# Kernel tuning notes

Measured on AMD Instinct MI355X. Metric: run time of the kernel, lower is better.

The kernel has to match this reference:

```python
"""Two layers of a hybrid streaming encoder with parallel head groups (Hymba-style), run for two request groups with the same weights.

Each layer: h = h + W_out( concat[ mixer_A(xn), mixer_B(xn) ] ), where xn = RMSNorm(h) and one combined input projection W_in feeds both mixers.
  mixer A (short gated convolution, 1024 channels): y_A = B * conv3_causal(C * X) * silu(Z_A)
  mixer B (gated DeltaNet, 8 heads x 128): causal conv4 + SiLU on q/k/v, L2-normalised q/k, beta = sigmoid(.),
    per-head decay g = -exp(A_log) * softplus(a + dt_bias); S_t = exp(g_t) (I - beta_t k_t k_t^T) S_{t-1} + beta_t k_t v_t^T,
    o_t = S_t^T q_t (exact chunked WY form), then RMSNorm(o) * w * silu(Z_B).
16 learned meta tokens are prepended to each new stream (group i) and dropped from the output; final RMSNorm.

Inputs:
  x_prompt       (BATCH, SEQ, D_MODEL)          first frames of new streams (positions 0..SEQ-1)
  x_sample       (DEC_BATCH, DEC_SEQ, D_MODEL)  next frames of running streams (positions PAST_LEN..)
  state_conv_a   (DEPTH, DEC_BATCH, 2, 1024)    last 2 conv-input rows (C*X) of mixer A
  state_conv_qkv (DEPTH, DEC_BATCH, 3, 3072)    last 3 pre-conv q|k|v rows of mixer B
  state_delta    (DEPTH, DEC_BATCH, 8, 128, 128) gated-delta state S (key dim x value dim)
  weights: meta_tokens (16, D), norm_w (DEPTH, D), w_in (DEPTH, D, 8208), conv_a_w (DEPTH, 3, 1024),
    conv_qkv_w (DEPTH, 4, 3072), a_log (DEPTH, 8), dt_bias (DEPTH, 8), o_norm_w (DEPTH, 128),
    w_out (DEPTH, 2048, D), final_norm_w (D,)
Output tuple:
  (y_prompt (BATCH, SEQ, D_MODEL), y_sample (DEC_BATCH, DEC_SEQ, D_MODEL),
   prompt_conv_a (DEPTH, BATCH, 2, 1024), prompt_conv_qkv (DEPTH, BATCH, 3, 3072), prompt_delta (DEPTH, BATCH, 8, 128, 128),
   sample_conv_a (DEPTH, DEC_BATCH, 2, 1024), sample_conv_qkv (DEPTH, DEC_BATCH, 3, 3072), sample_delta (DEPTH, DEC_BATCH, 8, 128, 128))
"""
import math
import jax, jax.numpy as jnp
from jax import lax
import numpy as np

D_MODEL = 2048
BATCH = 4
SEQ = 8192
DEPTH = 2
DEC_BATCH = 8
DEC_SEQ = 64

CHUNK = 64
N_META = 16
D_CONV_BR = 1024
CONV_A_W = 3
N_HEADS = 8
HEAD_DIM = 128
D_DELTA = N_HEADS * HEAD_DIM
D_QKV = 3 * D_DELTA
CONV_QKV_W = 4
D_MIX = D_CONV_BR + D_DELTA
PROJ_SIZES = (D_CONV_BR, D_CONV_BR, D_CONV_BR, D_CONV_BR, D_QKV, D_DELTA, N_HEADS, N_HEADS)
D_PROJ = sum(PROJ_SIZES)
PROJ_CUTS = [int(c) for c in np.cumsum(PROJ_SIZES)[:-1]]
EPS = 1e-6


def _rmsnorm(x, w):
    xf = x.astype(jnp.float32)
    y = xf * lax.rsqrt(jnp.mean(xf * xf, axis=-1, keepdims=True) + EPS) * w.astype(jnp.float32)
    return y.astype(x.dtype)


def _l2norm(x):
    return x * lax.rsqrt(jnp.sum(x * x, axis=-1, keepdims=True) + EPS)


def _causal_conv(u_full, w):
    width = w.shape[0]
    l = u_full.shape[1] - width + 1
    out = u_full[:, 0:l] * w[0]
    for j in range(1, width):
        out = out + u_full[:, j:j + l] * w[j]
    return out


def _gdn_chunked(q, k, v, g, beta, s0, chunk):
    """Exact gated delta rule in chunked WY form.
    q, k: (B, L, H, DK) (q pre-scaled), v: (B, L, H, DV), g, beta: (B, L, H), s0: (B, H, DK, DV); L % chunk == 0.
    Returns final state (B, H, DK, DV) and outputs (B, L, H, DV)."""
    b, l, h, _ = q.shape
    n = l // chunk

    def blk(t):
        t = t.reshape((b, n, chunk, h) + t.shape[3:])
        return jnp.moveaxis(t, (1, 3), (0, 2))

    qc, kc, vc, bc = blk(q), blk(k), blk(v), blk(beta)
    gc = jnp.cumsum(blk(g), axis=-1)
    idx = jnp.arange(chunk)
    causal = idx[:, None] >= idx[None, :]
    strict = idx[:, None] > idx[None, :]
    decay = jnp.exp(jnp.where(causal, gc[..., :, None] - gc[..., None, :], -jnp.inf))
    kk = jnp.einsum('nbhid,nbhjd->nbhij', kc * bc[..., None], kc) * decay
    eye = jnp.eye(chunk, dtype=kk.dtype)
    a_mat = jnp.where(strict, kk, 0.0) + eye
    t_mat = lax.linalg.triangular_solve(a_mat, jnp.broadcast_to(eye, a_mat.shape),
                                        left_side=True, lower=True, unit_diagonal=True)
    u = jnp.einsum('nbhij,nbhjd->nbhid', t_mat, vc * bc[..., None])
    w = jnp.einsum('nbhij,nbhjd->nbhid', t_mat, kc * (bc * jnp.exp(gc))[..., None])
    qk = jnp.einsum('nbhid,nbhjd->nbhij', qc, kc) * decay

    def step(s, inp):
        q_i, k_i, u_i, w_i, g_i, qk_i = inp
        v_new = u_i - jnp.einsum('bhcd,bhde->bhce', w_i, s)
        o = (jnp.einsum('bhcd,bhde->bhce', q_i * jnp.exp(g_i)[..., None], s)
             + jnp.einsum('bhij,bhje->bhie', qk_i, v_new))
        g_last = g_i[..., -1]
        s = (s * jnp.exp(g_last)[..., None, None]
             + jnp.einsum('bhcd,bhce->bhde', k_i * jnp.exp(g_last[..., None] - g_i)[..., None], v_new))
        return s, o

    s_fin, o = lax.scan(step, s0, (qc, kc, u, w, gc, qk))
    o = jnp.moveaxis(o, (0, 2), (1, 3)).reshape(b, l, h, v.shape[-1])
    return s_fin, o


def _layer(h, conv_a_prev, conv_qkv_prev, s_prev, n_meta,
           norm_w, w_in, conv_a_w, conv_qkv_w, a_log, dt_bias, o_norm_w, w_out):
    dt = h.dtype
    f32 = jnp.float32
    b, l, _ = h.shape
    xn = _rmsnorm(h, norm_w)
    proj = jnp.einsum('bld,dp->blp', xn, w_in)
    a_b, a_c, a_x, a_z, qkv, z_b, b_logit, a_logit = jnp.split(proj, PROJ_CUTS, axis=-1)

    u_full = jnp.concatenate([conv_a_prev.astype(dt), a_c * a_x], axis=1)
    y_a = a_b * _causal_conv(u_full, conv_a_w) * jax.nn.silu(a_z)
    new_conv_a = u_full[:, -(CONV_A_W - 1):]

    qkv_full = jnp.concatenate([conv_qkv_prev.astype(dt), qkv], axis=1)
    new_conv_qkv = qkv_full[:, -(CONV_QKV_W - 1):]
    qkv_c = jax.nn.silu(_causal_conv(qkv_full, conv_qkv_w)).astype(f32)
    q, k, v = jnp.split(qkv_c, 3, axis=-1)
    q = _l2norm(q.reshape(b, l, N_HEADS, HEAD_DIM)) * (HEAD_DIM ** -0.5)
    k = _l2norm(k.reshape(b, l, N_HEADS, HEAD_DIM))
    v = v.reshape(b, l, N_HEADS, HEAD_DIM)
    beta = jax.nn.sigmoid(b_logit.astype(f32))
    g = -jnp.exp(a_log.astype(f32)) * jax.nn.softplus(a_logit.astype(f32) + dt_bias.astype(f32))
    s = s_prev.astype(f32)
    if n_meta > 0:
        s, o_meta = _gdn_chunked(q[:, :n_meta], k[:, :n_meta], v[:, :n_meta],
                                 g[:, :n_meta], beta[:, :n_meta], s, n_meta)
        s, o_rest = _gdn_chunked(q[:, n_meta:], k[:, n_meta:], v[:, n_meta:],
                                 g[:, n_meta:], beta[:, n_meta:], s, CHUNK)
        o = jnp.concatenate([o_meta, o_rest], axis=1)
    else:
        s, o = _gdn_chunked(q, k, v, g, beta, s, min(l, CHUNK))
    o = _rmsnorm(o, o_norm_w) * jax.nn.silu(z_b.astype(f32).reshape(b, l, N_HEADS, HEAD_DIM))
    y_b = o.reshape(b, l, D_DELTA).astype(dt)

    y = jnp.einsum('blm,md->bld', jnp.concatenate([y_a, y_b], axis=-1), w_out)
    return h + y, new_conv_a, new_conv_qkv, s.astype(dt)


def setup_inputs(seed: int = 0) -> dict:
    key = jax.random.key(seed)
    ks = jax.random.split(key, 16)
    f32 = jnp.float32
    nrm = jax.random.normal
    x_prompt = nrm(ks[0], (BATCH, SEQ, D_MODEL), f32)
    x_sample = nrm(ks[1], (DEC_BATCH, DEC_SEQ, D_MODEL), f32)
    state_conv_a = nrm(ks[2], (DEPTH, DEC_BATCH, CONV_A_W - 1, D_CONV_BR), f32)
    state_conv_qkv = nrm(ks[3], (DEPTH, DEC_BATCH, CONV_QKV_W - 1, D_QKV), f32)
    state_delta = 0.1 * nrm(ks[4], (DEPTH, DEC_BATCH, N_HEADS, HEAD_DIM, HEAD_DIM), f32)
    meta_tokens = nrm(ks[5], (N_META, D_MODEL), f32)
    norm_w = 1.0 + 0.02 * nrm(ks[6], (DEPTH, D_MODEL), f32)
    w_in = nrm(ks[7], (DEPTH, D_MODEL, D_PROJ), f32) * (D_MODEL ** -0.5)
    conv_a_w = nrm(ks[8], (DEPTH, CONV_A_W, D_CONV_BR), f32) * (CONV_A_W ** -0.5)
    conv_qkv_w = nrm(ks[9], (DEPTH, CONV_QKV_W, D_QKV), f32) * (CONV_QKV_W ** -0.5)
    a_log = jnp.log(jax.random.uniform(ks[10], (DEPTH, N_HEADS), f32, 1.0, 16.0))
    dt0 = jnp.exp(jax.random.uniform(ks[11], (DEPTH, N_HEADS), f32, math.log(1e-3), math.log(1e-1)))
    dt_bias = dt0 + jnp.log(-jnp.expm1(-dt0))
    o_norm_w = 1.0 + 0.02 * nrm(ks[12], (DEPTH, HEAD_DIM), f32)
    w_out = nrm(ks[13], (DEPTH, D_MIX, D_MODEL), f32) * (D_MIX ** -0.5)
    final_norm_w = 1.0 + 0.02 * nrm(ks[14], (D_MODEL,), f32)
    return {"x_prompt": x_prompt, "x_sample": x_sample,
            "state_conv_a": state_conv_a, "state_conv_qkv": state_conv_qkv, "state_delta": state_delta,
            "meta_tokens": meta_tokens, "norm_w": norm_w, "w_in": w_in, "conv_a_w": conv_a_w,
            "conv_qkv_w": conv_qkv_w, "a_log": a_log, "dt_bias": dt_bias, "o_norm_w": o_norm_w,
            "w_out": w_out, "final_norm_w": final_norm_w}


def reference(x_prompt, x_sample, state_conv_a, state_conv_qkv, state_delta,
              meta_tokens, norm_w, w_in, conv_a_w, conv_qkv_w, a_log, dt_bias, o_norm_w,
              w_out, final_norm_w):
    dt = x_prompt.dtype
    b = x_prompt.shape[0]
    meta = jnp.broadcast_to(meta_tokens.astype(dt)[None], (b, N_META, D_MODEL))
    hp = jnp.concatenate([meta, x_prompt], axis=1)
    hs = x_sample
    zero_a = jnp.zeros((b, CONV_A_W - 1, D_CONV_BR), dt)
    zero_qkv = jnp.zeros((b, CONV_QKV_W - 1, D_QKV), dt)
    zero_s = jnp.zeros((b, N_HEADS, HEAD_DIM, HEAD_DIM), jnp.float32)
    p_a, p_qkv, p_s, s_a, s_qkv, s_s = [], [], [], [], [], []
    for layer in range(DEPTH):
        wts = (norm_w[layer], w_in[layer], conv_a_w[layer], conv_qkv_w[layer],
               a_log[layer], dt_bias[layer], o_norm_w[layer], w_out[layer])
        hp, ca, cq, st = _layer(hp, zero_a, zero_qkv, zero_s, N_META, *wts)
        p_a.append(ca); p_qkv.append(cq); p_s.append(st)
        hs, ca, cq, st = _layer(hs, state_conv_a[layer], state_conv_qkv[layer], state_delta[layer], 0, *wts)
        s_a.append(ca); s_qkv.append(cq); s_s.append(st)
    y_prompt = _rmsnorm(hp[:, N_META:], final_norm_w)
    y_sample = _rmsnorm(hs, final_norm_w)
    return (y_prompt, y_sample, jnp.stack(p_a), jnp.stack(p_qkv), jnp.stack(p_s),
            jnp.stack(s_a), jnp.stack(s_qkv), jnp.stack(s_s))
```

## Files before the change

### kernel.hip

```cpp
#include <hip/hip_runtime.h>
#include <hip/hip_bf16.h>
#include <hip/hip_cooperative_groups.h>
#include <cstdio>
namespace cg = cooperative_groups;

typedef unsigned short u16;
using bf16x8 = __attribute__((ext_vector_type(8))) short;
using f32x4 = __attribute__((ext_vector_type(4))) float;

constexpr int DM = 2048;
constexpr int NP = 8208;
constexpr int NPP = 8448;
constexpr int TP = 8208;
constexpr int ROWS_P = 4 * TP;
constexpr int ROWS = ROWS_P + 512;
constexpr int ROWSP = 33536;
constexpr int NCHUNK = 524;
constexpr int NITEM = NCHUNK * 8;
constexpr float EPS = 1e-6f;

constexpr long OFF_WTIN = 0;
constexpr long OFF_WTOUT = OFF_WTIN + 2L * NPP * DM * 2;
constexpr long OFF_HB = OFF_WTOUT + 2L * DM * DM * 2;
constexpr long OFF_PROJ = OFF_HB + (long)ROWSP * DM * 2;
constexpr long OFF_YMIX = OFF_PROJ + (long)ROWS * NP * 2;
constexpr long OFF_SUMSQ = OFF_YMIX + (long)ROWSP * DM * 2;
constexpr long OFF_EGL = OFF_SUMSQ + 3L * ROWSP * 4;
constexpr long OFF_QK = OFF_EGL + 16896;
constexpr long OFF_UT = OFF_QK + (long)NITEM * 4096 * 2;
constexpr long WS_END = OFF_UT + (long)NITEM * 8192 * 2;
constexpr long OOFF_W = 0;
constexpr long OOFF_QG = OOFF_W + (long)NITEM * 8192 * 2;
constexpr long OOFF_KPT = OOFF_QG + (long)NITEM * 8192 * 2;
constexpr long YS_OFF = 67108864L;
constexpr long PCA_OFF = YS_OFF + 1048576L;
constexpr long PCQ_OFF = PCA_OFF + 16384L;
constexpr long PD_OFF = PCQ_OFF + 73728L;
constexpr long SCA_OFF = PD_OFF + 1048576L;
constexpr long SCQ_OFF = SCA_OFF + 32768L;
constexpr long SD_OFF = SCQ_OFF + 147456L;

struct Params {
  const float *xp, *xs, *sca, *scq, *sdel, *meta, *normw, *win, *cvaw, *cvqw, *alog, *dtb, *onw, *wout, *fnw;
  float* out;
  unsigned char* ws;
};

typedef __bf16 bf16x2_t __attribute__((ext_vector_type(2)));
typedef float f32x2_t __attribute__((ext_vector_type(2)));
__device__ __forceinline__ unsigned pack2(float a, float b) {
#if defined(__HIP_DEVICE_COMPILE__)
  f32x2_t v = {a, b};
  return __builtin_bit_cast(unsigned, __builtin_convertvector(v, bf16x2_t));
#else
  return 0u;
#endif
}
__device__ __forceinline__ u16 f2bf(float f) { return (u16)(pack2(f, 0.f) & 0xffffu); }
__device__ __forceinline__ int opaque_tid() { int t; asm volatile("v_mov_b32 %0, %1" : "=v"(t) : "v"((int)threadIdx.x)); return t; }
__device__ __forceinline__ float bf2f(u16 h) { return __uint_as_float(((unsigned)h) << 16); }
__device__ __forceinline__ uint2 pack4(float a, float b, float c, float d) { return make_uint2(pack2(a, b), pack2(c, d)); }
__device__ __forceinline__ void unpack4(uint2 v, float* o) {
  o[0] = __uint_as_float(v.x << 16); o[1] = __uint_as_float(v.x & 0xffff0000u);
  o[2] = __uint_as_float(v.y << 16); o[3] = __uint_as_float(v.y & 0xffff0000u);
}
__device__ __forceinline__ void unpack8(uint4 v, float* o) {
  o[0] = __uint_as_float(v.x << 16); o[1] = __uint_as_float(v.x & 0xffff0000u);
  o[2] = __uint_as_float(v.y << 16); o[3] = __uint_as_float(v.y & 0xffff0000u);
  o[4] = __uint_as_float(v.z << 16); o[5] = __uint_as_float(v.z & 0xffff0000u);
  o[6] = __uint_as_float(v.w << 16); o[7] = __uint_as_float(v.w & 0xffff0000u);
}
__device__ __forceinline__ float silu_f(float x) { return x * __frcp_rn(1.f + __expf(-x)); }
__device__ __forceinline__ f32x4 mfma16(bf16x8 a, bf16x8 b, f32x4 c) {
  return __builtin_amdgcn_mfma_f32_16x16x32_bf16(a, b, c, 0, 0, 0);
}
__device__ __forceinline__ bf16x8 ldfrag(const u16* base, int stride, int row, int k) {
  return *reinterpret_cast<const bf16x8*>(base + row * stride + k);
}

__device__ __forceinline__ void l2_touch(const void* ptr) {
  (void)ptr;
}
__device__ __forceinline__ unsigned touch_ld(const void* ptr) { return *reinterpret_cast<const unsigned*>(ptr); }
__device__ __forceinline__ void touch_use(unsigned& acc, unsigned v) { asm volatile("v_add_u32 %0, %0, %1" : "+v"(acc) : "v"(v)); }

__device__ __forceinline__ f32x4 mm16(const float* X, int xr, int xc, const float* Y, int yr, int yc, int kn, int fr, int fq) {
  f32x4 c = {0.f, 0.f, 0.f, 0.f};
  for (int k0 = 0; k0 < kn; k0 += 4) {
    const float a = X[(xr + fr) * 68 + xc + k0 + fq];
    const float b = Y[(yr + k0 + fq) * 68 + yc + fr];
    c = __builtin_amdgcn_mfma_f32_16x16x4f32(a, b, c, 0, 0, 0);
  }
  return c;
}

__device__ __forceinline__ void transpose_tiles(const float* __restrict__ src, u16* __restrict__ dst, const float* __restrict__ scale,
                                                int nsrc, int ntile_n, unsigned char* smem) {
  float* tile = (float*)smem;
  const int tid = opaque_tid();
  const int ntiles = 32 * ntile_n;
  for (int t = blockIdx.x; t < ntiles; t += gridDim.x) {
    const int kt = t & 31, nt = t >> 5;
    const int k0 = kt * 64, n0 = nt * 64;
    {
      const int nl = tid & 63, kb = tid >> 6;
#pragma unroll
      for (int it = 0; it < 8; ++it) {
        const int kl = kb + it * 8;
        const int n = n0 + nl;
        float v = 0.f;
        if (n < nsrc) v = src[(long)(k0 + kl) * nsrc + n] * (scale ? scale[k0 + kl] : 1.f);
        tile[kl * 65 + nl] = v;
      }
// ... 167 lines not shown
                                                                acc[ai][bj][m][n][2] * rs, acc[ai][bj][m][n][3] * rs);
              }
          }
        }
    } else {
      u16* hb = (u16*)(p.ws + OFF_HB);
      float* sumsq = (float*)(p.ws + OFF_SUMSQ) + (long)(EPI == 2 ? 1 : 2) * ROWSP;
#pragma unroll
      for (int bj = 0; bj < 2; ++bj)
#pragma unroll
        for (int n = 0; n < 2; ++n) {
          const int tok = ecol + bj * HALF + wc * 32 + n * 16 + fr;
          float* dst = nullptr;
          if (EPI == 3) {
            if (tok < ROWS_P) {
              const int b = tok / TP, t = tok - b * TP;
              if (t >= 16) dst = p.out + ((long)b * 8192 + (t - 16)) * DM;
            } else if (tok < ROWS) {
              dst = p.out + YS_OFF + (long)(tok - ROWS_P) * DM;
            }
          }
          u16* hrow = hb + (long)tok * DM;
          float rsum = 0.f;
#pragma unroll
          for (int ai = 0; ai < 2; ++ai)
#pragma unroll
            for (int m = 0; m < 4; ++m) {
              const int n0 = erow + ai * HALF + wr * 64 + m * 16 + fq * 4;
              float r4[4];
              unpack4(*reinterpret_cast<const uint2*>(hrow + n0), r4);
              float v[4];
#pragma unroll
              for (int j = 0; j < 4; ++j) { v[j] = acc[ai][bj][m][n][j] + r4[j]; rsum += v[j] * v[j]; }
              if (EPI == 2) *reinterpret_cast<uint2*>(hrow + n0) = pack4(v[0], v[1], v[2], v[3]);
              else if (dst) *reinterpret_cast<float4*>(dst + n0) = make_float4(v[0], v[1], v[2], v[3]);
            }
          rsum += __shfl_xor(rsum, 16); rsum += __shfl_xor(rsum, 32);
          if (fq == 0) atomicAdd(&sumsq[tok], rsum);
        }
    }
  }
  __syncthreads();
#undef TILE_RC
#undef SA
#undef SB
#undef OA
#undef OB
#undef STAGE
#undef LDA
#undef LDB
#undef MMA
}

__device__ __forceinline__ void chunk_geom(int cid, int& row0, int& nvalid, int& prevmode, int& sidx, bool& lastc) {
  if (cid < 516) {
    const int s = cid / 129, c = cid - s * 129;
    sidx = s; lastc = (c == 128);
    if (c == 0) { row0 = s * TP; nvalid = 16; prevmode = 0; }
    else { row0 = s * TP + 16 + (c - 1) * 64; nvalid = 64; prevmode = 1; }
  } else {
    sidx = cid - 516; row0 = ROWS_P + sidx * 64; nvalid = 64; prevmode = 2; lastc = true;
  }
}

__device__ __forceinline__ long item_slot(int cid, int h) {
  if (cid < 516) { const int s = cid / 129, c = cid - s * 129; return (long)((s * 8 + h) * 129 + c); }
  return (long)(4128 + (cid - 516) * 8 + h);
}

__device__ __forceinline__ void chunk_prep(const Params& p, int layer, int item, unsigned char* smem) {
  const int tid = opaque_tid() & 511, wv = __builtin_amdgcn_readfirstlane(tid >> 6), lane = tid & 63, fr = lane & 15, fq = lane >> 4;
  const int cid = item >> 3, h = item & 7;
  int row0, nvalid, prevmode, sidx; bool lastc;
  chunk_geom(cid, row0, nvalid, prevmode, sidx, lastc);
  u16* sKB = (u16*)smem;
  u16* sK = sKB + 64 * 136;
  u16* sQ = sK + 64 * 136;
  u16* sVBT = sQ + 64 * 136;
  u16* sKBGT = sVBT + 128 * 72;
  u16* sT = sKBGT + 128 * 72;
  float* sA = (float*)(sT + 64 * 72);
  float* sBeta = sA + 64 * 68;
  float* sGc = sBeta + 64;
  float* sTf = (float*)smem;
  float* sY = sTf + 64 * 68;
  int zoff;
  asm volatile("v_mov_b32 %0, 0" : "=v"(zoff));
  const u16* proj = (const u16*)(p.ws + OFF_PROJ);
  const long slot = item_slot(cid, h);
  u16* Wd = (u16*)((unsigned char*)p.out) + slot * 24576;
  u16* QG = Wd + 8192;
  u16* KPT = Wd + 16384;
  u16* UTd = (u16*)(p.ws + OFF_QK) + slot * 12288;
  u16* QKd = UTd + 8192;
  float* EGL = (float*)(p.ws + OFF_EGL);

  unsigned tch = 0;
  {
    const int nitem = item + gridDim.x;
    if (nitem < NITEM) {
      int nrow0, nnv, npm, nsi; bool nl;
      chunk_geom(nitem >> 3, nrow0, nnv, npm, nsi, nl);
      const int nh = nitem & 7;
      if (tid < 402) {
        const int r = tid / 6, m6 = tid - r * 6;
        tch = touch_ld(proj + (long)(nrow0 - 3 + r) * NP + 4096 + (m6 >> 1) * 1024 + nh * 128 + (m6 & 1) * 64);
      } else if (tid >= 448) {
        tch = touch_ld(proj + (long)(nrow0 + (tid - 448)) * NP + 8192 + nh);
      }
    }
  }
  if (wv == 0) {
    float beta = 0.f, g = 0.f;
    if (lane < nvalid) {
      const long rb = (long)(row0 + lane) * NP;
      const float bl = bf2f(proj[rb + 8192 + h]);
      const float al = bf2f(proj[rb + 8200 + h]) + p.dtb[layer * 8 + h];
      beta = 1.f / (1.f + expf(-bl));
      const float sp = (al > 20.f) ? al : log1pf(expf(al));
      g = -expf(p.alog[layer * 8 + h]) * sp;
    }
    float gc = g;
#pragma unroll
    for (int o = 1; o < 64; o <<= 1) { const float t = __shfl_up(gc, o); if (lane >= o) gc += t; }
    sBeta[lane] = beta; sGc[lane] = gc;
  }

  const int rg = tid >> 5, cg = tid & 31, i0 = rg * 4, d0 = cg * 4;
  float qv[4][4], kv[4][4], vv[4][4];
#pragma unroll
  for (int mat = 0; mat < 3; ++mat) {
    const int ch = mat * 1024 + h * 128 + d0;
    const int colbase = 4096 + ch;
    float xr[7][4];
#pragma unroll
    for (int a = 0; a < 7; ++a) {
      const int ri = i0 - 3 + a;
      if (ri >= 0 || prevmode == 1) {
        uint2 raw = *reinterpret_cast<const uint2*>(proj + (long)(row0 + ri) * NP + colbase);
        unpack4(raw, xr[a]);
      } else if (prevmode == 2) {
        const float4 v = *reinterpret_cast<const float4*>(p.scq + ((long)(layer * 8 + sidx) * 3 + (3 + ri)) * 3072 + ch);
        xr[a][0] = v.x; xr[a][1] = v.y; xr[a][2] = v.z; xr[a][3] = v.w;
      } else {
        xr[a][0] = xr[a][1] = xr[a][2] = xr[a][3] = 0.f;
      }
    }
    if (lastc && rg == 15) {
      float* dst = p.out + (prevmode == 2 ? SCQ_OFF + (long)(layer * 8 + sidx) * 3 * 3072 : PCQ_OFF + (long)(layer * 4 + sidx) * 3 * 3072) + ch;
#pragma unroll
      for (int a = 4; a < 7; ++a)
        *reinterpret_cast<float4*>(dst + (a - 4) * 3072) = make_float4(xr[a][0], xr[a][1], xr[a][2], xr[a][3]);
    }
    float cw[4][4];
#pragma unroll
    for (int j = 0; j < 4; ++j) {
      const float4 v = *reinterpret_cast<const float4*>(p.cvqw + (long)(layer * 4 + j) * 3072 + ch);
      cw[j][0] = v.x; cw[j][1] = v.y; cw[j][2] = v.z; cw[j][3] = v.w;
    }
#pragma unroll
    for (int ii = 0; ii < 4; ++ii)
#pragma unroll
      for (int e = 0; e < 4; ++e) {
        float o = 0.f;
#pragma unroll
        for (int j = 0; j < 4; ++j) o += cw[j][e] * xr[ii + j][e];
        o = silu_f(o);
        if (mat == 0) qv[ii][e] = o; else if (mat == 1) kv[ii][e] = o; else vv[ii][e] = o;
      }
  }
#pragma unroll
  for (int ii = 0; ii < 4; ++ii) {
    float sq = 0.f, sk = 0.f;
#pragma unroll
    for (int e = 0; e < 4; ++e) { sq += qv[ii][e] * qv[ii][e]; sk += kv[ii][e] * kv[ii][e]; }
#pragma unroll
    for (int o = 1; o < 32; o <<= 1) { sq += __shfl_xor(sq, o); sk += __shfl_xor(sk, o); }
    const float rq = rsqrtf(sq + EPS) * 0.08838834764831845f, rk = rsqrtf(sk + EPS);
    const bool valid = (i0 + ii) < nvalid;
#pragma unroll
    for (int e = 0; e < 4; ++e) {
      qv[ii][e] = valid ? qv[ii][e] * rq : 0.f;
      kv[ii][e] = valid ? kv[ii][e] * rk : 0.f;
      vv[ii][e] = valid ? vv[ii][e] : 0.f;
    }
  }
  __syncthreads();
  float beta[4], gcv[4];
#pragma unroll
  for (int ii = 0; ii < 4; ++ii) { beta[ii] = sBeta[i0 + ii]; gcv[ii] = sGc[i0 + ii]; }
  const float glast = sGc[63];
  if (tid == 0) EGL[slot] = expf(glast);

#pragma unroll
  for (int ii = 0; ii < 4; ++ii) {
    const int i = i0 + ii;
    const float b = beta[ii], eg = __expf(gcv[ii]);
    *reinterpret_cast<uint2*>(sKB + i * 136 + d0) = pack4(kv[ii][0] * b, kv[ii][1] * b, kv[ii][2] * b, kv[ii][3] * b);
    *reinterpret_cast<uint2*>(sK + i * 136 + d0) = pack4(kv[ii][0], kv[ii][1], kv[ii][2], kv[ii][3]);
    *reinterpret_cast<uint2*>(sQ + i * 136 + d0) = pack4(qv[ii][0], qv[ii][1], qv[ii][2], qv[ii][3]);
    *reinterpret_cast<uint2*>(QG + i * 128 + d0) = pack4(qv[ii][0] * eg, qv[ii][1] * eg, qv[ii][2] * eg, qv[ii][3] * eg);
  }
  {
    float bg[4], kd[4];
#pragma unroll
    for (int ii = 0; ii < 4; ++ii) { bg[ii] = beta[ii] * __expf(gcv[ii]); kd[ii] = __expf(glast - gcv[ii]); }
#pragma unroll
    for (int e = 0; e < 4; ++e) {
      const int d = d0 + e;
      *reinterpret_cast<uint2*>(sVBT + d * 72 + i0) = pack4(vv[0][e] * beta[0], vv[1][e] * beta[1], vv[2][e] * beta[2], vv[3][e] * beta[3]);
      *reinterpret_cast<uint2*>(sKBGT + d * 72 + i0) = pack4(kv[0][e] * bg[0], kv[1][e] * bg[1], kv[2][e] * bg[2], kv[3][e] * bg[3]);
      *reinterpret_cast<uint2*>(KPT + d * 64 + i0) = pack4(kv[0][e] * kd[0], kv[1][e] * kd[1], kv[2][e] * kd[2], kv[3][e] * kd[3]);
    }
  }
  __syncthreads();
  {
    const int ib = wv >> 1;
#pragma unroll
    for (int jj = 0; jj < 2; ++jj) {
      const int jb = (wv & 1) * 2 + jj;
      f32x4 c = {0.f, 0.f, 0.f, 0.f}, c2 = {0.f, 0.f, 0.f, 0.f};
#pragma unroll
      for (int kk = 0; kk < 4; ++kk) {
        const bf16x8 a = ldfrag(sKB, 136, ib * 16 + fr, kk * 32 + fq * 8);
        const bf16x8 b = ldfrag(sK, 136, jb * 16 + fr, kk * 32 + fq * 8);
        c = mfma16(a, b, c);
        const bf16x8 b2 = ldfrag(sQ, 136, ib * 16 + fr, kk * 32 + fq * 8);
        c2 = mfma16(b, b2, c2);
      }
      {
        const int j = jb * 16 + fr;
        const float gj = sGc[j];
#pragma unroll
        for (int r = 0; r < 4; ++r) {
          const int i = ib * 16 + fq * 4 + r;
          sA[i * 68 + j] = (i > j) ? c[r] * __expf(sGc[i] - gj) : 0.f;
        }
      }
      {
        const int i = ib * 16 + fr;
        const float gi = sGc[i];
        float o[4];
#pragma unroll
        for (int r = 0; r < 4; ++r) {
          const int j = jb * 16 + fq * 4 + r;
          o[r] = (i >= j) ? c2[r] * __expf(gi - sGc[j]) : 0.f;
        }
        *reinterpret_cast<uint2*>(QKd + i * 64 + jb * 16 + fq * 4) = pack4(o[0], o[1], o[2], o[3]);
      }
    }
  }
  __syncthreads();
  {
    for (int e = tid; e < 64 * 68; e += 512) sTf[e] = 0.f;
    __syncthreads();
    if (wv < 4 && lane < 16) {
      const float* Ab = sA + (wv * 16) * 68 + wv * 16 + zoff;
      float t[16], ac[16], an[16];
      t[0] = (lane == 0) ? 1.f : 0.f;
      sTf[(wv * 16) * 68 + wv * 16 + lane] = t[0];
      ac[0] = Ab[68];
#pragma unroll
      for (int i = 1; i < 16; ++i) {
        if (i + 1 < 16) {
#pragma unroll
          for (int j = 0; j <= i; ++j) an[j] = Ab[(i + 1) * 68 + j];
        }
        float a = (lane == i) ? 1.f : 0.f;
#pragma unroll
        for (int j = 0; j < i; ++j) a -= ac[j] * t[j];
        t[i] = a;
        sTf[(wv * 16 + i) * 68 + wv * 16 + lane] = a;
        if (i + 1 < 16) {
#pragma unroll
          for (int j = 0; j <= i; ++j) ac[j] = an[j];
        }
        __builtin_amdgcn_sched_barrier(0);
      }
    }
    __syncthreads();
    if (wv < 2) {
      const int o = wv * 32;
      const f32x4 c = mm16(sA, o + 16, o, sTf, o, o, 16, fr, fq);
#pragma unroll
      for (int r = 0; r < 4; ++r) sY[(o + 16 + fq * 4 + r) * 68 + o + fr] = c[r];
    }
    __syncthreads();
    if (wv < 2) {
      const int o = wv * 32;
      const f32x4 c = mm16(sTf, o + 16, o + 16, sY, o + 16, o, 16, fr, fq);
#pragma unroll
      for (int r = 0; r < 4; ++r) sTf[(o + 16 + fq * 4 + r) * 68 + o + fr] = -c[r];
    }
    __syncthreads();
    if (wv < 4) {
      const int bi = wv >> 1, bj = wv & 1;
      const f32x4 c = mm16(sA, 32 + bi * 16, 0, sTf, 0, bj * 16, 32, fr, fq);
#pragma unroll
      for (int r = 0; r < 4; ++r) sY[(32 + bi * 16 + fq * 4 + r) * 68 + bj * 16 + fr] = c[r];
    }
    __syncthreads();
    if (wv < 4) {
      const int bi = wv >> 1, bj = wv & 1;
      const f32x4 c = mm16(sTf, 32 + bi * 16, 32, sY, 32, bj * 16, 32, fr, fq);
#pragma unroll
      for (int r = 0; r < 4; ++r) sTf[(32 + bi * 16 + fq * 4 + r) * 68 + bj * 16 + fr] = -c[r];
    }
    __syncthreads();
    {
      const int i = tid >> 3, j0 = (tid & 7) * 8;
      float v[8];
#pragma unroll
      for (int e = 0; e < 8; ++e) v[e] = sTf[i * 68 + j0 + e];
      uint4 o;
      o.x = pack2(v[0], v[1]); o.y = pack2(v[2], v[3]); o.z = pack2(v[4], v[5]); o.w = pack2(v[6], v[7]);
      *reinterpret_cast<uint4*>(sT + i * 72 + j0) = o;
    }
  }
  __syncthreads();
  {
    const int ib = wv >> 1;
#pragma unroll
    for (int x = 0; x < 4; ++x) {
      const int dvb = (wv & 1) * 4 + x;
      f32x4 c = {0.f, 0.f, 0.f, 0.f};
#pragma unroll
      for (int kk = 0; kk < 2; ++kk)
        c = mfma16(ldfrag(sT, 72, ib * 16 + fr, kk * 32 + fq * 8), ldfrag(sVBT, 72, dvb * 16 + fr, kk * 32 + fq * 8), c);
      *reinterpret_cast<uint2*>(UTd + (dvb * 16 + fr) * 64 + ib * 16 + fq * 4) = pack4(c[0], c[1], c[2], c[3]);
    }
#pragma unroll
    for (int ib2 = 0; ib2 < 4; ++ib2) {
      f32x4 c = {0.f, 0.f, 0.f, 0.f};
#pragma unroll
      for (int kk = 0; kk < 2; ++kk)
        c = mfma16(ldfrag(sKBGT, 72, wv * 16 + fr, kk * 32 + fq * 8), ldfrag(sT, 72, ib2 * 16 + fr, kk * 32 + fq * 8), c);
      *reinterpret_cast<uint2*>(Wd + (ib2 * 16 + fr) * 128 + wv * 16 + fq * 4) = pack4(c[0], c[1], c[2], c[3]);
    }
  }
  __syncthreads();
  {
    unsigned tacc = 0;
    touch_use(tacc, tch);
    if (tacc == 0x9e3779b9u) ((volatile float*)EGL)[NITEM + 9] = 1.f;
  }
}

__device__ __forceinline__ void gdn_scan(const Params& p, int layer, int widx, unsigned char* smem) {
  const int tid = opaque_tid() & 511, wv = __builtin_amdgcn_readfirstlane(tid >> 6), lane = tid & 63, fr = lane & 15, fq = lane >> 4;
  const bool is_prompt = widx < 128;
  int s, h, sl, nsteps, cid0;
  if (is_prompt) { s = widx >> 5; h = (widx >> 2) & 7; sl = widx & 3; nsteps = 129; cid0 = s * 129; }
  else { const int j = widx - 128; s = j >> 5; h = (j >> 2) & 7; sl = j & 3; nsteps = 1; cid0 = 516 + s; }
  const int dv0 = sl * 32;
  u16* sST = (u16*)smem;
  u16* sVT = sST + 32 * 136;
  u16* sO = sVT + 32 * 72;
  const u16* R1g = (const u16*)((const unsigned char*)p.out);
  const u16* R2g = (const u16*)(p.ws + OFF_QK);
  const float* EGL = (const float*)(p.ws + OFF_EGL);
  const long slot0 = item_slot(cid0, h);
  const int rowbase = is_prompt ? s * TP : ROWS_P + s * 64;
  u16* ymix = (u16*)(p.ws + OFF_YMIX);

  f32x4 accS[2];
#pragma unroll
  for (int nb = 0; nb < 2; ++nb) {
    if (is_prompt) { accS[nb][0] = 0.f; accS[nb][1] = 0.f; accS[nb][2] = 0.f; accS[nb][3] = 0.f; }
    else {
      const float4 v = *reinterpret_cast<const float4*>(p.sdel + ((long)(layer * 8 + s) * 8 + h) * 16384 + (wv * 16 + fr) * 128 + dv0 + nb * 16 + fq * 4);
      accS[nb][0] = v.x; accS[nb][1] = v.y; accS[nb][2] = v.z; accS[nb][3] = v.w;
    }
#pragma unroll
    for (int r = 0; r < 4; ++r) sST[(nb * 16 + fq * 4 + r) * 136 + wv * 16 + fr] = f2bf(accS[nb][r]);
  }
  __syncthreads();
  const int part = wv >> 2;
  const int ib = wv & 3;
  int zoff;
  asm volatile("v_mov_b32 %0, 0" : "=v"(zoff));
#define LDS_BAR() asm volatile("s_waitcnt lgkmcnt(0)\n\ts_barrier" ::: "memory")
#define SCAN_LOAD(IT, F, G, KPF, UU0, UU1, EG) do { \
    const u16* R1p = R1g + (IT) * 24576; const u16* R2p = R2g + (IT) * 12288; \
    _Pragma("unroll") for (int kk = 0; kk < 2; ++kk) \
      KPF[kk] = *reinterpret_cast<const bf16x8*>(R1p + 16384 + (wv * 16 + fr) * 64 + kk * 32 + fq * 8); \
    EG = EGL[(IT) + zoff]; \
    { const u16* Fp = R1p + part * 8192;     \
      _Pragma("unroll") for (int kk = 0; kk < 4; ++kk) \
        F[kk] = *reinterpret_cast<const bf16x8*>(Fp + (ib * 16 + fr) * 128 + kk * 32 + fq * 8); } \
    if (part == 0) { \
      UU0 = *reinterpret_cast<const uint2*>(R2p + (dv0 + fr) * 64 + ib * 16 + fq * 4); \
      UU1 = *reinterpret_cast<const uint2*>(R2p + (dv0 + 16 + fr) * 64 + ib * 16 + fq * 4); \
    } else { \
      _Pragma("unroll") for (int kk = 0; kk < 2; ++kk) \
        G[kk] = *reinterpret_cast<const bf16x8*>(R2p + 8192 + (ib * 16 + fr) * 64 + kk * 32 + fq * 8); } } while (0)
#define SCAN_FLUSH(PROW0, PNV) do { \
    if (tid < 256) { const int i_ = tid >> 2, sg_ = tid & 3; \
      if (i_ < (PNV)) *reinterpret_cast<uint4*>(ymix + (long)((PROW0) + i_) * DM + 1024 + h * 128 + dv0 + sg_ * 8) = \
          *reinterpret_cast<const uint4*>(sO + i_ * 40 + sg_ * 8); } } while (0)
#define SCAN_STEP(STEP, F, G, KPF, UU0, UU1, EGLV, FN, GN, KPFN, UU0N, UU1N, EGLN) do { \
    const int row0 = (is_prompt && (STEP) > 0) ? rowbase + 16 + ((STEP) - 1) * 64 : rowbase; \
    const int nvalid = (is_prompt && (STEP) == 0) ? 16 : 64; \
    { const long itn = slot0 + min((STEP) + 2, nsteps - 1); \
      SCAN_LOAD(itn, FN, GN, KPFN, UU0N, UU1N, EGLN); } \
    if ((STEP) > 0) SCAN_FLUSH(prow0, pnv); \
    f32x4 c0 = {0.f, 0.f, 0.f, 0.f}, c1 = {0.f, 0.f, 0.f, 0.f}; \
    _Pragma("unroll") for (int kk = 0; kk < 4; ++kk) { \
      c0 = mfma16(F[kk], ldfrag(sST, 136, fr, kk * 32 + fq * 8), c0); \
      c1 = mfma16(F[kk], ldfrag(sST, 136, 16 + fr, kk * 32 + fq * 8), c1); } \
    if (part == 0) { \
      float u0[4], u1[4]; \
      unpack4(UU0, u0); unpack4(UU1, u1); \
      *reinterpret_cast<uint2*>(sVT + fr * 72 + ib * 16 + fq * 4) = pack4(u0[0] - c0[0], u0[1] - c0[1], u0[2] - c0[2], u0[3] - c0[3]); \
      *reinterpret_cast<uint2*>(sVT + (16 + fr) * 72 + ib * 16 + fq * 4) = pack4(u1[0] - c1[0], u1[1] - c1[1], u1[2] - c1[2], u1[3] - c1[3]); } \
    LDS_BAR(); \
    _Pragma("unroll") for (int nb = 0; nb < 2; ++nb) { \
      f32x4 c = accS[nb]; \
      c[0] *= EGLV; c[1] *= EGLV; c[2] *= EGLV; c[3] *= EGLV; \
      _Pragma("unroll") for (int kk = 0; kk < 2; ++kk) \
        c = mfma16(ldfrag(sVT, 72, nb * 16 + fr, kk * 32 + fq * 8), KPF[kk], c); \
      accS[nb] = c; \
      _Pragma("unroll") for (int r = 0; r < 4; ++r) sST[(nb * 16 + fq * 4 + r) * 136 + wv * 16 + fr] = f2bf(c[r]); } \
    if (part == 1) { \
      _Pragma("unroll") for (int kk = 0; kk < 2; ++kk) { \
        c0 = mfma16(G[kk], ldfrag(sVT, 72, fr, kk * 32 + fq * 8), c0); \
        c1 = mfma16(G[kk], ldfrag(sVT, 72, 16 + fr, kk * 32 + fq * 8), c1); } \
      _Pragma("unroll") for (int r = 0; r < 4; ++r) { \
        sO[(ib * 16 + fq * 4 + r) * 40 + fr] = f2bf(c0[r]); \
        sO[(ib * 16 + fq * 4 + r) * 40 + 16 + fr] = f2bf(c1[r]); } } \
    LDS_BAR(); \
    prow0 = row0; pnv = nvalid; } while (0)
  bf16x8 fA[4], gA[2], kpfA[2]; uint2 u0A, u1A; float eglA;
  bf16x8 fB[4], gB[2], kpfB[2]; uint2 u0B, u1B; float eglB;
  bf16x8 fC[4], gC[2], kpfC[2]; uint2 u0C, u1C; float eglC;
  int prow0 = 0, pnv = 0;
  SCAN_LOAD(slot0, fA, gA, kpfA, u0A, u1A, eglA);
  SCAN_LOAD(slot0 + min(1, nsteps - 1), fB, gB, kpfB, u0B, u1B, eglB);
  for (int step = 0; step < nsteps; step += 3) {
    SCAN_STEP(step, fA, gA, kpfA, u0A, u1A, eglA, fC, gC, kpfC, u0C, u1C, eglC);
    if (step + 1 < nsteps) SCAN_STEP(step + 1, fB, gB, kpfB, u0B, u1B, eglB, fA, gA, kpfA, u0A, u1A, eglA);
    if (step + 2 < nsteps) SCAN_STEP(step + 2, fC, gC, kpfC, u0C, u1C, eglC, fB, gB, kpfB, u0B, u1B, eglB);
  }
  SCAN_FLUSH(prow0, pnv);
#undef SCAN_STEP
#undef SCAN_FLUSH
#undef SCAN_LOAD
  float* dst = p.out + (is_prompt ? PD_OFF + ((long)(layer * 4 + s) * 8 + h) * 16384 : SD_OFF + ((long)(layer * 8 + s) * 8 + h) * 16384);
#pragma unroll
  for (int nb = 0; nb < 2; ++nb)
    *reinterpret_cast<float4*>(dst + (wv * 16 + fr) * 128 + dv0 + nb * 16 + fq * 4) = make_float4(accS[nb][0], accS[nb][1], accS[nb][2], accS[nb][3]);
  __syncthreads();
}

constexpr int NUNIT = 4 * 513 + 32;
__device__ __forceinline__ void mixer_a_group(const Params& p, int layer, int ug) {
  const int tid = opaque_tid() & 511;
  const int uid = ug * 4 + (tid >> 7);
  if (uid >= NUNIT) return;
  const int c0 = (tid & 127) * 8;
  int row0, sidx; bool first, last, samp;
  if (uid < 2052) { sidx = uid / 513; const int k = uid - sidx * 513; row0 = sidx * TP + 16 * k; first = (k == 0); last = (k == 512); samp = false; }
  else { const int v = uid - 2052; sidx = v >> 2; const int k = v & 3; row0 = ROWS_P + sidx * 64 + 16 * k; first = (k == 0); last = (k == 3); samp = true; }
  const u16* proj = (const u16*)(p.ws + OFF_PROJ);
  u16* ymix = (u16*)(p.ws + OFF_YMIX);
  float w0[8], w1[8], w2[8], um2[8], um1[8];
  {
    const float* cw = p.cvaw + (long)layer * 3 * 1024 + c0;
#pragma unroll
    for (int e = 0; e < 8; ++e) { w0[e] = cw[e]; w1[e] = cw[1024 + e]; w2[e] = cw[2048 + e]; }
  }
  if (first) {
    if (samp) {
      const float* st = p.sca + (long)(layer * 8 + sidx) * 2 * 1024 + c0;
#pragma unroll
      for (int e = 0; e < 8; ++e) { um2[e] = st[e]; um1[e] = st[1024 + e]; }
    } else {
#pragma unroll
      for (int e = 0; e < 8; ++e) { um2[e] = 0.f; um1[e] = 0.f; }
// ... 14 lines not shown
#pragma unroll
    for (int q = 0; q < 4; ++q) {
      const long rb = (long)(row0 + t0 + q) * NP + c0;
      rbv[q] = *reinterpret_cast<const uint4*>(proj + rb);
      rcv[q] = *reinterpret_cast<const uint4*>(proj + rb + 1024);
      rxv[q] = *reinterpret_cast<const uint4*>(proj + rb + 2048);
      rzv[q] = *reinterpret_cast<const uint4*>(proj + rb + 3072);
    }
#pragma unroll
    for (int q = 0; q < 4; ++q) {
      float b[8], c[8], x[8], z[8], y[8];
      unpack8(rbv[q], b); unpack8(rcv[q], c); unpack8(rxv[q], x); unpack8(rzv[q], z);
#pragma unroll
      for (int e = 0; e < 8; ++e) {
        const float u = c[e] * x[e];
        const float cv = w0[e] * um2[e] + w1[e] * um1[e] + w2[e] * u;
        y[e] = b[e] * cv * silu_f(z[e]);
        um2[e] = um1[e]; um1[e] = u;
      }
      uint4 o;
      o.x = pack2(y[0], y[1]); o.y = pack2(y[2], y[3]); o.z = pack2(y[4], y[5]); o.w = pack2(y[6], y[7]);
      *reinterpret_cast<uint4*>(ymix + (long)(row0 + t0 + q) * DM + c0) = o;
    }
  }
  if (last) {
    float* dst = p.out + (samp ? SCA_OFF + (long)(layer * 8 + sidx) * 2 * 1024 : PCA_OFF + (long)(layer * 4 + sidx) * 2 * 1024) + c0;
#pragma unroll
    for (int e = 0; e < 8; ++e) { dst[e] = um2[e]; dst[1024 + e] = um1[e]; }
  }
}

__device__ __forceinline__ void phase_post(const Params& p, int layer) {
  const int tid = opaque_tid() & 511;
  const u16* proj = (const u16*)(p.ws + OFF_PROJ);
  u16* ymix = (u16*)(p.ws + OFF_YMIX);
  const int hh = (tid >> 4) & 7, d = (tid & 15) * 8;
  float w[8];
#pragma unroll
  for (int e = 0; e < 8; ++e) w[e] = p.onw[layer * 128 + d + e];
  for (int g = blockIdx.x; g < ROWS / 4; g += gridDim.x) {
    const int row = g * 4 + (tid >> 7);
    u16* op = ymix + (long)row * DM + 1024 + hh * 128 + d;
    float o[8], z[8];
    unpack8(*reinterpret_cast<const uint4*>(op), o);
    unpack8(*reinterpret_cast<const uint4*>(proj + (long)row * NP + 7168 + hh * 128 + d), z);
    float ss = 0.f;
#pragma unroll
    for (int e = 0; e < 8; ++e) ss += o[e] * o[e];
    ss += __shfl_xor(ss, 1); ss += __shfl_xor(ss, 2); ss += __shfl_xor(ss, 4); ss += __shfl_xor(ss, 8);
    const float rs = rsqrtf(ss * (1.f / 128.f) + EPS);
    float y[8];
#pragma unroll
    for (int e = 0; e < 8; ++e) y[e] = o[e] * rs * w[e] * silu_f(z[e]);
    uint4 ov;
    ov.x = pack2(y[0], y[1]); ov.y = pack2(y[2], y[3]); ov.z = pack2(y[4], y[5]); ov.w = pack2(y[6], y[7]);
    *reinterpret_cast<uint4*>(op) = ov;
  }
}

__device__ __forceinline__ void phase_final(const Params& p) {
  const int tid = opaque_tid() & 511, wv = tid >> 6, lane = tid & 63;
  const float* sumsq = (const float*)(p.ws + OFF_SUMSQ) + 2L * ROWSP;
  for (int r = blockIdx.x * 8 + wv; r < ROWS; r += gridDim.x * 8) {
    float* dst;
    if (r < ROWS_P) {
      const int b = r / TP, t = r - b * TP;
      if (t < 16) continue;
      dst = p.out + ((long)b * 8192 + (t - 16)) * DM;
    } else {
      dst = p.out + YS_OFF + (long)(r - ROWS_P) * DM;
    }
    const float rs = rsqrtf(sumsq[r] * (1.f / DM) + EPS);
#pragma unroll
    for (int i = 0; i < 8; ++i) {
      const int c = (i * 64 + lane) * 4;
      float4 v = *reinterpret_cast<const float4*>(dst + c);
      const float4 w = *reinterpret_cast<const float4*>(p.fnw + c);
      v.x *= rs * w.x; v.y *= rs * w.y; v.z *= rs * w.z; v.w *= rs * w.w;
      *reinterpret_cast<float4*>(dst + c) = v;
    }
  }
}

typedef const __attribute__((address_space(4))) Params* CParamsPtr;
__device__ __forceinline__ Params ldparams(CParamsPtr q) {
#if defined(__HIP_DEVICE_COMPILE__)
  asm volatile("" : "+s"(q));
  Params r;
  r.xp = q->xp; r.xs = q->xs; r.sca = q->sca; r.scq = q->scq; r.sdel = q->sdel; r.meta = q->meta; r.normw = q->normw; r.win = q->win;
  r.cvaw = q->cvaw; r.cvqw = q->cvqw; r.alog = q->alog; r.dtb = q->dtb; r.onw = q->onw; r.wout = q->wout; r.fnw = q->fnw;
  r.out = q->out; r.ws = q->ws;
  return r;
#else
  return Params{};
#endif
}

__global__ void __launch_bounds__(512) mega(Params p_unused) {
  extern __shared__ __attribute__((aligned(16))) unsigned char smem[];
  cg::grid_group grid = cg::this_grid();
  CParamsPtr kp = (CParamsPtr)__builtin_amdgcn_kernarg_segment_ptr();
  { const Params p = ldparams(kp); phase_prep(p, smem); }
  grid.sync();
  for (int layer = 0; layer < 2; ++layer) {
    { const Params p = ldparams(kp); gemm_phase<1>(p, layer, smem); }
    grid.sync();
    { const Params p = ldparams(kp); for (int item = blockIdx.x; item < NITEM; item += gridDim.x) chunk_prep(p, layer, item, smem); }
    grid.sync();
    {
      const Params p = ldparams(kp);
      const int G = gridDim.x, b = blockIdx.x;
      if (G >= 256) {
        if (b < 128) gdn_scan(p, layer, (((b & 7) + 8 * (b >> 5)) << 2) + ((b >> 3) & 3), smem);
        else {
          if (b < 256) { gdn_scan(p, layer, b, smem); gdn_scan(p, layer, b + 128, smem); }
          for (int ug = b - 128; ug < (NUNIT + 3) / 4; ug += G - 128) mixer_a_group(p, layer, ug);
        }
      } else {
        for (int w = b; w < 384; w += G) gdn_scan(p, layer, w, smem);
        for (int ug = b; ug < (NUNIT + 3) / 4; ug += G) mixer_a_group(p, layer, ug);
      }
    }
    grid.sync();
    { const Params p = ldparams(kp); phase_post(p, layer); }
    grid.sync();
    { const Params p = ldparams(kp); if (layer == 0) gemm_phase<2>(p, layer, smem); else gemm_phase<3>(p, layer, smem); }
    grid.sync();
  }
  { const Params p = ldparams(kp); phase_final(p); }
}

extern "C" void kernel_launch(void* const* d_in, const int* in_sizes, int n_in,
                              void* d_out, int out_size, void* d_ws, size_t ws_size,
                              hipStream_t stream) {
  constexpr size_t kLds = 131072;
  static int grid_blocks = 0;
  if (!grid_blocks) {
    int dev = 0, cus = 0, per_cu = 0;
    (void)hipGetDevice(&dev);
    (void)hipDeviceGetAttribute(&cus, hipDeviceAttributeMultiprocessorCount, dev);
    (void)hipFuncSetAttribute((const void*)mega, hipFuncAttributeMaxDynamicSharedMemorySize, (int)kLds);
    (void)hipOccupancyMaxActiveBlocksPerMultiprocessor(&per_cu, (const void*)mega, 512, kLds);
    if (per_cu < 1) per_cu = 1;
    grid_blocks = cus * per_cu;
    if (ws_size < (size_t)WS_END) fprintf(stderr, "workspace too small: %zu < %ld\n", ws_size, WS_END);
  }
  Params p{};
  p.xp = (const float*)d_in[0]; p.xs = (const float*)d_in[1]; p.sca = (const float*)d_in[2]; p.scq = (const float*)d_in[3];
  p.sdel = (const float*)d_in[4]; p.meta = (const float*)d_in[5]; p.normw = (const float*)d_in[6]; p.win = (const float*)d_in[7];
  p.cvaw = (const float*)d_in[8]; p.cvqw = (const float*)d_in[9]; p.alog = (const float*)d_in[10]; p.dtb = (const float*)d_in[11];
  p.onw = (const float*)d_in[12]; p.wout = (const float*)d_in[13]; p.fnw = (const float*)d_in[14];
  p.out = (float*)d_out; p.ws = (unsigned char*)d_ws;
  void* args[] = {&p};
  hipError_t e = hipLaunchCooperativeKernel((void*)mega, dim3(grid_blocks), dim3(512), args, kLds, stream);
  if (e != hipSuccess) fprintf(stderr, "cooperative launch failed: %s (grid %d)\n", hipGetErrorString(e), grid_blocks);
}
```

Baseline: 4.687 ms.

## Use hierarchical XCD-aware grid barrier and store chunk intermediates in MFMA fragment order

Result: faster. 4.369 ms (-6.8%).

```diff
diff --git a/kernel.hip b/kernel.hip
--- a/kernel.hip
+++ b/kernel.hip
@@ -28,7 +28,8 @@
 constexpr long OFF_EGL = OFF_SUMSQ + 3L * ROWSP * 4;
 constexpr long OFF_QK = OFF_EGL + 16896;
 constexpr long OFF_UT = OFF_QK + (long)NITEM * 4096 * 2;
-constexpr long WS_END = OFF_UT + (long)NITEM * 8192 * 2;
+constexpr long OFF_BAR = OFF_UT + (long)NITEM * 8192 * 2;
+constexpr long WS_END = OFF_BAR + 16384;
 constexpr long OOFF_W = 0;
 constexpr long OOFF_QG = OOFF_W + (long)NITEM * 8192 * 2;
 constexpr long OOFF_KPT = OOFF_QG + (long)NITEM * 8192 * 2;
@@ -362,6 +363,7 @@
   float* sA = (float*)(sT + 64 * 72);
   float* sBeta = sA + 64 * 68;
   float* sGc = sBeta + 64;
+  u16* sKPT = (u16*)(sGc + 64);
   float* sTf = (float*)smem;
   float* sY = sTf + 64 * 68;
   int zoff;
@@ -475,11 +477,11 @@
 #pragma unroll
   for (int ii = 0; ii < 4; ++ii) {
     const int i = i0 + ii;
-    const float b = beta[ii], eg = __expf(gcv[ii]);
+    const float b = beta[ii];
     *reinterpret_cast<uint2*>(sKB + i * 136 + d0) = pack4(kv[ii][0] * b, kv[ii][1] * b, kv[ii][2] * b, kv[ii][3] * b);
     *reinterpret_cast<uint2*>(sK + i * 136 + d0) = pack4(kv[ii][0], kv[ii][1], kv[ii][2], kv[ii][3]);
     *reinterpret_cast<uint2*>(sQ + i * 136 + d0) = pack4(qv[ii][0], qv[ii][1], qv[ii][2], qv[ii][3]);
-    *reinterpret_cast<uint2*>(QG + i * 128 + d0) = pack4(qv[ii][0] * eg, qv[ii][1] * eg, qv[ii][2] * eg, qv[ii][3] * eg);
+
   }
   {
     float bg[4], kd[4];
@@ -490,10 +492,25 @@
       const int d = d0 + e;
       *reinterpret_cast<uint2*>(sVBT + d * 72 + i0) = pack4(vv[0][e] * beta[0], vv[1][e] * beta[1], vv[2][e] * beta[2], vv[3][e] * beta[3]);
       *reinterpret_cast<uint2*>(sKBGT + d * 72 + i0) = pack4(kv[0][e] * bg[0], kv[1][e] * bg[1], kv[2][e] * bg[2], kv[3][e] * bg[3]);
-      *reinterpret_cast<uint2*>(KPT + d * 64 + i0) = pack4(kv[0][e] * kd[0], kv[1][e] * kd[1], kv[2][e] * kd[2], kv[3][e] * kd[3]);
+      *reinterpret_cast<uint2*>(sKPT + d * 72 + i0) = pack4(kv[0][e] * kd[0], kv[1][e] * kd[1], kv[2][e] * kd[2], kv[3][e] * kd[3]);
     }
   }
   __syncthreads();
+#pragma unroll
+  for (int t2 = 0; t2 < 2; ++t2) {
+    {
+      const int qib = wv >> 1, qkk = (wv & 1) * 2 + t2;
+      const bf16x8 qf = ldfrag(sQ, 136, qib * 16 + fr, qkk * 32 + fq * 8);
+      const float eg = __expf(sGc[qib * 16 + fr]);
+      float qx[8];
+      unpack8(__builtin_bit_cast(uint4, qf), qx);
+      uint4 o;
+      o.x = pack2(qx[0] * eg, qx[1] * eg); o.y = pack2(qx[2] * eg, qx[3] * eg);
+      o.z = pack2(qx[4] * eg, qx[5] * eg); o.w = pack2(qx[6] * eg, qx[7] * eg);
+      *reinterpret_cast<uint4*>(QG + (((qib * 4 + qkk) * 64 + lane) << 3)) = o;
+    }
+    *reinterpret_cast<bf16x8*>(KPT + (((wv * 2 + t2) * 64 + lane) << 3)) = ldfrag(sKPT, 72, wv * 16 + fr, t2 * 32 + fq * 8);
+  }
   {
     const int ib = wv >> 1;
 #pragma unroll
@@ -526,7 +543,7 @@
           const int j = jb * 16 + fq * 4 + r;
           o[r] = (i >= j) ? c2[r] * __expf(gi - sGc[j]) : 0.f;
         }
-        *reinterpret_cast<uint2*>(QKd + i * 64 + jb * 16 + fq * 4) = pack4(o[0], o[1], o[2], o[3]);
+        *reinterpret_cast<uint2*>(QKd + ((((ib * 2 + (jb >> 1)) * 64) + ((jb & 1) * 2 + (fq >> 1)) * 16 + fr) << 3) + (fq & 1) * 4) = pack4(o[0], o[1], o[2], o[3]);
       }
     }
   }
@@ -607,7 +624,7 @@
 #pragma unroll
       for (int kk = 0; kk < 2; ++kk)
         c = mfma16(ldfrag(sT, 72, ib * 16 + fr, kk * 32 + fq * 8), ldfrag(sVBT, 72, dvb * 16 + fr, kk * 32 + fq * 8), c);
-      *reinterpret_cast<uint2*>(UTd + (dvb * 16 + fr) * 64 + ib * 16 + fq * 4) = pack4(c[0], c[1], c[2], c[3]);
+      *reinterpret_cast<uint2*>(UTd + (((dvb * 4 + ib) * 64 + lane) << 2)) = pack4(c[0], c[1], c[2], c[3]);
     }
 #pragma unroll
     for (int ib2 = 0; ib2 < 4; ++ib2) {
@@ -615,7 +632,7 @@
 #pragma unroll
       for (int kk = 0; kk < 2; ++kk)
         c = mfma16(ldfrag(sKBGT, 72, wv * 16 + fr, kk * 32 + fq * 8), ldfrag(sT, 72, ib2 * 16 + fr, kk * 32 + fq * 8), c);
-      *reinterpret_cast<uint2*>(Wd + (ib2 * 16 + fr) * 128 + wv * 16 + fq * 4) = pack4(c[0], c[1], c[2], c[3]);
+      *reinterpret_cast<uint2*>(Wd + ((((ib2 * 4 + (wv >> 1)) * 64) + ((wv & 1) * 2 + (fq >> 1)) * 16 + fr) << 3) + (fq & 1) * 4) = pack4(c[0], c[1], c[2], c[3]);
     }
   }
   __syncthreads();
@@ -663,17 +680,17 @@
 #define SCAN_LOAD(IT, F, G, KPF, UU0, UU1, EG) do { \
     const u16* R1p = R1g + (IT) * 24576; const u16* R2p = R2g + (IT) * 12288; \
     _Pragma("unroll") for (int kk = 0; kk < 2; ++kk) \
-      KPF[kk] = *reinterpret_cast<const bf16x8*>(R1p + 16384 + (wv * 16 + fr) * 64 + kk * 32 + fq * 8); \
+      KPF[kk] = *reinterpret_cast<const bf16x8*>(R1p + 16384 + (((wv * 2 + kk) * 64 + lane) << 3)); \
     EG = EGL[(IT) + zoff]; \
     { const u16* Fp = R1p + part * 8192;     \
       _Pragma("unroll") for (int kk = 0; kk < 4; ++kk) \
-        F[kk] = *reinterpret_cast<const bf16x8*>(Fp + (ib * 16 + fr) * 128 + kk * 32 + fq * 8); } \
+        F[kk] = *reinterpret_cast<const bf16x8*>(Fp + (((ib * 4 + kk) * 64 + lane) << 3)); } \
     if (part == 0) { \
-      UU0 = *reinterpret_cast<const uint2*>(R2p + (dv0 + fr) * 64 + ib * 16 + fq * 4); \
-      UU1 = *reinterpret_cast<const uint2*>(R2p + (dv0 + 16 + fr) * 64 + ib * 16 + fq * 4); \
+      UU0 = *reinterpret_cast<const uint2*>(R2p + ((((sl * 2) * 4 + ib) * 64 + lane) << 2)); \
+      UU1 = *reinterpret_cast<const uint2*>(R2p + ((((sl * 2 + 1) * 4 + ib) * 64 + lane) << 2)); \
     } else { \
       _Pragma("unroll") for (int kk = 0; kk < 2; ++kk) \
-        G[kk] = *reinterpret_cast<const bf16x8*>(R2p + 8192 + (ib * 16 + fr) * 64 + kk * 32 + fq * 8); } } while (0)
+        G[kk] = *reinterpret_cast<const bf16x8*>(R2p + 8192 + (((ib * 2 + kk) * 64 + lane) << 3)); } } while (0)
 #define SCAN_FLUSH(PROW0, PNV) do { \
     if (tid < 256) { const int i_ = tid >> 2, sg_ = tid & 3; \
       if (i_ < (PNV)) *reinterpret_cast<uint4*>(ymix + (long)((PROW0) + i_) * DM + 1024 + h * 128 + dv0 + sg_ * 8) = \
@@ -854,6 +871,68 @@
   }
 }
 
+#define XB_TMO      128
+#define XB_XCNT(j)  (256  + 64 * (j))
+#define XB_XSUB(j)  (1280 + 64 * (j))
+#define XB_XGEN(j)  (2304 + 64 * (j))
+#define XB_TOP      3328
+#define XB_TOPGEN   3392
+#define XCD_BAR_WORDS 3456
+#define XB_SPIN_CAP (1u << 18)
+#define LAS __attribute__((address_space(3)))
+__device__ __forceinline__ unsigned xb_ld(unsigned* p)              { return __hip_atomic_load(p, __ATOMIC_RELAXED, __HIP_MEMORY_SCOPE_AGENT); }
+__device__ __forceinline__ unsigned xb_add(unsigned* p, unsigned v) { return __hip_atomic_fetch_add(p, v, __ATOMIC_RELAXED, __HIP_MEMORY_SCOPE_AGENT); }
+__device__ __forceinline__ unsigned xb_xcc_id() { return (unsigned)__builtin_amdgcn_s_getreg((3 << 11) | 20) & 0xFu; }
+#define XB_SPIN(cond, bar) do { unsigned _sp = 0; while (cond) { __builtin_amdgcn_s_sleep(1); \
+    if ((++_sp & 255u) == 0u) { if (xb_ld(&(bar)[XB_TMO])) break; if (_sp > XB_SPIN_CAP) { atomicAdd(&(bar)[XB_TMO], 1u); break; } } } } while (0)
+struct XcdBarrier { unsigned* bar; unsigned x; volatile LAS unsigned* st; };
+__device__ __forceinline__ XcdBarrier xcd_barrier_post(unsigned* bar, volatile LAS unsigned* st) {
+  XcdBarrier b; b.bar = bar; b.x = xb_xcc_id(); b.st = st;
+  if (threadIdx.x == 0) (void)xb_add(&bar[XB_XCNT(b.x)], 1u);
+  return b;
+}
+__device__ __forceinline__ void xcd_barrier_complete(unsigned* bar, unsigned x, unsigned& nloc, unsigned& nx) {
+  const unsigned G = gridDim.x * gridDim.y * gridDim.z;
+  unsigned sum, cnt, mine, sp = 0u;
+  for (;;) {
+    sum = 0u; cnt = 0u; mine = 0u;
+#pragma unroll
+    for (unsigned j = 0; j < 16; ++j) { const unsigned c = xb_ld(&bar[XB_XCNT(j)]); sum += c; cnt += (c > 0u) ? 1u : 0u; mine = (j == x) ? c : mine; }
+    if (sum == G) break;
+    __builtin_amdgcn_s_sleep(1);
+    if ((++sp & 255u) == 0u) { if (xb_ld(&bar[XB_TMO])) break; if (sp > XB_SPIN_CAP) { atomicAdd(&bar[XB_TMO], 1u); break; } }
+  }
+  nloc = mine > 0u ? mine : 1u; nx = cnt > 0u ? cnt : 1u;
+}
+__device__ __forceinline__ void xcd_barrier(const XcdBarrier& b) {
+  asm volatile("s_waitcnt vmcnt(0)" ::: "memory");
+  __syncthreads();
+  if (threadIdx.x == 0) {
+    unsigned* bar = b.bar;
+    __builtin_amdgcn_s_waitcnt(0);
+    unsigned nloc = b.st[0], nx = b.st[1];
+    if (nloc == 0u) { xcd_barrier_complete(bar, b.x, nloc, nx); b.st[0] = nloc; b.st[1] = nx; }
+    const unsigned old = xb_add(&bar[XB_XSUB(b.x)], 1u);
+    const unsigned gen = old / nloc;
+    if (old + 1u == (gen + 1u) * nloc) {
+      __builtin_amdgcn_fence(__ATOMIC_RELEASE, "agent");
+      asm volatile("s_waitcnt vmcnt(0)" ::: "memory");
+      const unsigned og = xb_add(&bar[XB_TOP], 1u);
+      const unsigned tg = og / nx;
+      if (og + 1u == (tg + 1u) * nx) xb_add(&bar[XB_TOPGEN], 1u);
+      else XB_SPIN(xb_ld(&bar[XB_TOPGEN]) == tg, bar);
+      __builtin_amdgcn_fence(__ATOMIC_ACQUIRE, "agent");
+      xb_add(&bar[XB_XGEN(b.x)], 1u);
+      asm volatile("s_waitcnt vmcnt(0)" ::: "memory");
+    } else {
+      XB_SPIN(xb_ld(&bar[XB_XGEN(b.x)]) == gen, bar);
+      __builtin_amdgcn_fence(__ATOMIC_ACQUIRE, "agent");
+      asm volatile("s_waitcnt vmcnt(0)" ::: "memory");
+    }
+  }
+  __syncthreads();
+}
+
 typedef const __attribute__((address_space(4))) Params* CParamsPtr;
 __device__ __forceinline__ Params ldparams(CParamsPtr q) {
 #if defined(__HIP_DEVICE_COMPILE__)
@@ -872,13 +951,18 @@
   extern __shared__ __attribute__((aligned(16))) unsigned char smem[];
   cg::grid_group grid = cg::this_grid();
   CParamsPtr kp = (CParamsPtr)__builtin_amdgcn_kernarg_segment_ptr();
+  volatile LAS unsigned* xst = (volatile LAS unsigned*)(smem + 147440);
+  if (threadIdx.x < 2) xst[threadIdx.x] = 0u;
+  __syncthreads();
+  XcdBarrier xb;
+  { const Params p = ldparams(kp); xb = xcd_barrier_post((unsigned*)(p.ws + OFF_BAR), xst); }
   { const Params p = ldparams(kp); phase_prep(p, smem); }
   grid.sync();
   for (int layer = 0; layer < 2; ++layer) {
     { const Params p = ldparams(kp); gemm_phase<1>(p, layer, smem); }
-    grid.sync();
+    xcd_barrier(xb);
     { const Params p = ldparams(kp); for (int item = blockIdx.x; item < NITEM; item += gridDim.x) chunk_prep(p, layer, item, smem); }
-    grid.sync();
+    xcd_barrier(xb);
     {
       const Params p = ldparams(kp);
       const int G = gridDim.x, b = blockIdx.x;
@@ -893,11 +977,11 @@
         for (int ug = b; ug < (NUNIT + 3) / 4; ug += G) mixer_a_group(p, layer, ug);
       }
     }
-    grid.sync();
+    xcd_barrier(xb);
     { const Params p = ldparams(kp); phase_post(p, layer); }
-    grid.sync();
+    xcd_barrier(xb);
     { const Params p = ldparams(kp); if (layer == 0) gemm_phase<2>(p, layer, smem); else gemm_phase<3>(p, layer, smem); }
-    grid.sync();
+    xcd_barrier(xb);
   }
   { const Params p = ldparams(kp); phase_final(p); }
 }
@@ -905,7 +989,7 @@
 extern "C" void kernel_launch(void* const* d_in, const int* in_sizes, int n_in,
                               void* d_out, int out_size, void* d_ws, size_t ws_size,
                               hipStream_t stream) {
-  constexpr size_t kLds = 131072;
+  constexpr size_t kLds = 147456;
   static int grid_blocks = 0;
   if (!grid_blocks) {
     int dev = 0, cus = 0, per_cu = 0;
@@ -923,6 +1007,7 @@
   p.cvaw = (const float*)d_in[8]; p.cvqw = (const float*)d_in[9]; p.alog = (const float*)d_in[10]; p.dtb = (const float*)d_in[11];
   p.onw = (const float*)d_in[12]; p.wout = (const float*)d_in[13]; p.fnw = (const float*)d_in[14];
   p.out = (float*)d_out; p.ws = (unsigned char*)d_ws;
+  (void)hipMemsetAsync((unsigned char*)d_ws + OFF_BAR, 0, XCD_BAR_WORDS * sizeof(unsigned), stream);
   void* args[] = {&p};
   hipError_t e = hipLaunchCooperativeKernel((void*)mega, dim3(grid_blocks), dim3(512), args, kLds, stream);
   if (e != hipSuccess) fprintf(stderr, "cooperative launch failed: %s (grid %d)\n", hipGetErrorString(e), grid_blocks);
```
